# Kernel tuning notes

Measured on AMD Instinct MI355X. Metric: run time of the kernel, lower is better.

The kernel has to match this reference:

```python
import math
import jax, jax.numpy as jnp
from jax import lax
import numpy as np

D_MODEL = 4096
BATCH = 8
SEQ = 2048
DEPTH = 2

GRID_W = 64
CTX_LEN = 256
HEAD_DIM = 128
A_WIDTH = (3 * D_MODEL) // 8
A_HEADS = A_WIDTH // HEAD_DIM
A_QK_DIM = HEAD_DIM // 2
A_V_DIM = HEAD_DIM
B_WIDTH = (3 * D_MODEL) // 8
B_HEADS = B_WIDTH // HEAD_DIM
B_HEAD_DIM = HEAD_DIM
C_WIDTH = D_MODEL - A_WIDTH - B_WIDTH
C_BLOCKS = 16
C_BLOCK_DIM = C_WIDTH // C_BLOCKS
MIX_WIDTH = A_WIDTH + B_WIDTH + C_WIDTH
SPLIT_SIZES = (A_WIDTH, A_WIDTH, A_WIDTH, A_WIDTH,
               B_WIDTH, B_WIDTH, B_WIDTH, B_WIDTH,
               C_WIDTH, C_WIDTH)
IN_WIDTH = 4 * A_WIDTH + 4 * B_WIDTH + 2 * C_WIDTH

NA_KH = 8
NA_KW = 16
ROPE_THETA = 10000.0
RGLRU_C = 8.0
CONV_W = 4
CONV_LEFT = 2
Q_BLOCK = 128
NORM_EPS = 1e-6
SUBLN_EPS = 1e-5
NEG_INF = -1e30


def rms_norm(x, w, eps=NORM_EPS):
    x32 = x.astype(jnp.float32)
    y = x32 * lax.rsqrt(jnp.mean(x32 * x32, axis=-1, keepdims=True) + eps)
    return (y * w.astype(jnp.float32)).astype(x.dtype)


def split_columns(p):
    points = [int(v) for v in np.cumsum(SPLIT_SIZES)[:-1]]
    return jnp.split(p, points, axis=-1)


def _rope_1d(x, pos):
    n = x.shape[-1] // 2
    freqs = ROPE_THETA ** (-jnp.arange(n, dtype=jnp.float32) / n)
    ang = pos.astype(jnp.float32)[:, None] * freqs[None, :]
    cos = jnp.cos(ang)[None, :, None, None, :]
    sin = jnp.sin(ang)[None, :, None, None, :]
    x32 = x.astype(jnp.float32)
    x1, x2 = x32[..., :n], x32[..., n:]
    return jnp.concatenate([x1 * cos - x2 * sin, x2 * cos + x1 * sin], axis=-1).astype(x.dtype)


def axial_rope(x, rows, cols):
    half = x.shape[-1] // 2
    return jnp.concatenate([_rope_1d(x[..., :half], rows), _rope_1d(x[..., half:], cols)], axis=-1)


def diff_softmax_attn(q, k, v, lam):
    s = jnp.einsum('bqhnd,bkhnd->nbhqk', q, k).astype(jnp.float32) * (A_QK_DIM ** -0.5)
    p = jax.nn.softmax(s, axis=-1)
    attn = (p[0] - lam * p[1]).astype(v.dtype)
    return jnp.einsum('bhqk,bkhe->bqhe', attn, v)


def diff_attention_latent(q, k_all, v_all, lam):
    bn, s = q.shape[:2]
    nqb = s // Q_BLOCK
    qb = q.reshape(bn, nqb, Q_BLOCK, *q.shape[2:]).swapaxes(0, 1)
    o = lax.map(lambda q_blk: diff_softmax_attn(q_blk, k_all, v_all, lam), qb)
    return o.swapaxes(0, 1).reshape(bn, s, *o.shape[3:])


def dense_attn(q, k, v):
    s = jnp.einsum('bqhd,bkhd->bhqk', q, k).astype(jnp.float32) * (q.shape[-1] ** -0.5)
    p = jax.nn.softmax(s, axis=-1).astype(v.dtype)
    return jnp.einsum('bhqk,bkhd->bqhd', p, v)


def neighbourhood_attention(q, k, v, k_ctx, v_ctx, rpb):
    bn, s, h, dh = q.shape
    rows_n = s // GRID_W
    kh = min(NA_KH, rows_n)
    w = GRID_W
    scale = dh ** -0.5
    n_ctx = k_ctx.shape[1]
    q_rows = q.reshape(bn, rows_n, w, h, dh).swapaxes(0, 1)
    k_grid = k.reshape(bn, rows_n, w, h, dh)
    v_grid = v.reshape(bn, rows_n, w, h, dh)
    cq = jnp.arange(w)
    c0 = jnp.clip(cq - NA_KW // 2, 0, w - NA_KW)
    ck = jnp.arange(w)
    col_valid = (ck[None, :] >= c0[:, None]) & (ck[None, :] < c0[:, None] + NA_KW)
    dc_idx = jnp.clip(ck[None, :] - cq[:, None] + NA_KW - 1, 0, 2 * NA_KW - 2)
    rpb_col = rpb[:, :, dc_idx].astype(jnp.float32)

    def row_block(args):
        r, q_row = args
        r0 = jnp.clip(r - kh // 2, 0, rows_n - kh)
        k_slab = lax.dynamic_slice_in_dim(k_grid, r0, kh, axis=1)
        v_slab = lax.dynamic_slice_in_dim(v_grid, r0, kh, axis=1)
        dr_idx = r0 + jnp.arange(kh) - r + NA_KH - 1
        bias = jnp.transpose(rpb_col[:, dr_idx], (0, 2, 1, 3))
        s_nb = jnp.einsum('bqhd,bikhd->bhqik', q_row, k_slab).astype(jnp.float32) * scale + bias[None]
        s_nb = jnp.where(col_valid[:, None, :], s_nb, NEG_INF)
        s_ctx = jnp.einsum('bqhd,bkhd->bhqk', q_row, k_ctx).astype(jnp.float32) * scale
        p = jax.nn.softmax(jnp.concatenate([s_ctx, s_nb.reshape(bn, h, w, kh * w)], axis=-1),
                           axis=-1).astype(v.dtype)
        p_nb = p[..., n_ctx:].reshape(bn, h, w, kh, w)
        return (jnp.einsum('bhqk,bkhd->bqhd', p[..., :n_ctx], v_ctx)
                + jnp.einsum('bhqik,bikhd->bqhd', p_nb, v_slab))

    o = lax.map(row_block, (jnp.arange(rows_n), q_rows))
    return o.swapaxes(0, 1).reshape(bn, s, h * dh)


def dwconv_centred(u, w, b):
    s = u.shape[1]
    up = jnp.pad(u, ((0, 0), (CONV_LEFT, CONV_W - 1 - CONV_LEFT), (0, 0)))
    acc = b
    for j in range(CONV_W):
        acc = acc + w[j] * up[:, j:j + s]
    return acc


def linear_scan(a, b, h0, reverse):
    if reverse:
        a = jnp.flip(a, axis=1)
        b = jnp.flip(b, axis=1)
    b = b.at[:, 0].add(a[:, 0] * h0)

    def combine(e1, e2):
        a1, b1 = e1
        a2, b2 = e2
        return a1 * a2, a2 * b1 + b2

    _, h = lax.associative_scan(combine, (a, b), axis=1)
    final = h[:, -1]
    if reverse:
        h = jnp.flip(h, axis=1)
    return h, final


def rglru_gates(u32, wa, ba, wx, bx, lam):
    bn, s, _ = u32.shape
    ub = u32.reshape(bn, s, C_BLOCKS, C_BLOCK_DIM)
    r = jax.nn.sigmoid(jnp.einsum('bsni,nij->bsnj', ub, wa.astype(jnp.float32)).reshape(bn, s, C_WIDTH)
                       + ba.astype(jnp.float32))
    i = jax.nn.sigmoid(jnp.einsum('bsni,nij->bsnj', ub, wx.astype(jnp.float32)).reshape(bn, s, C_WIDTH)
                       + bx.astype(jnp.float32))
    log_a = -RGLRU_C * r * jax.nn.softplus(-lam.astype(jnp.float32))
    a = jnp.exp(log_a)
    b = jnp.sqrt(-jnp.expm1(2.0 * log_a)) * (i * u32)
    return a, b


def rglru_bidirectional(u_lat, u_ctx, wa, ba, wx, bx, lam, need_ctx):
    bn = u_lat.shape[0]
    ul32 = u_lat.astype(jnp.float32)
    uc32 = u_ctx.astype(jnp.float32)
    y_lat = []
    y_ctx = []
    for d in range(2):
        rev = d == 1
        a_c, b_c = rglru_gates(uc32, wa[d], ba[d], wx[d], bx[d], lam[d])
        h_c, fin_c = linear_scan(a_c, b_c, jnp.zeros((bn, C_WIDTH), jnp.float32), rev)
        a_l, b_l = rglru_gates(ul32, wa[d], ba[d], wx[d], bx[d], lam[d])
        h_l, _ = linear_scan(a_l, b_l, fin_c, rev)
        y_lat.append(h_l)
        y_ctx.append(h_c)
    out_lat = (y_lat[0] + y_lat[1]).astype(u_lat.dtype)
    out_ctx = (y_ctx[0] + y_ctx[1]).astype(u_ctx.dtype) if need_ctx else None
    return out_lat, out_ctx


def hybrid_layer(l, x, ctx, c, c_ctx, ada_w, ada_b, norm_w, w_in, w_out, lambda_qk, subln_w, rpb,
                 conv_w, conv_b, rg_wa, rg_ba, rg_wx, rg_bx, rg_lambda, need_ctx):
    bn, s, d = x.shape
    n_ctx = ctx.shape[1]
    t = jnp.arange(s)
    rows = t // GRID_W
    cols = t % GRID_W

    mod = jax.nn.silu(c) @ ada_w + ada_b
    shift, scale, gate = jnp.split(mod[:, None, :], 3, axis=-1)
    mod_c = jax.nn.silu(c_ctx) @ ada_w + ada_b
    shift_c, scale_c, gate_c = jnp.split(mod_c, 3, axis=-1)
    hx = rms_norm(x, norm_w) * (1.0 + scale) + shift
    hc = rms_norm(ctx, norm_w) * (1.0 + scale_c) + shift_c

    qa, ka, va, ga, qb, kb, vb, gb, xc, gc = split_columns(hx @ w_in)
    qa_c, ka_c, va_c, ga_c, qb_c, kb_c, vb_c, gb_c, xc_c, gc_c = split_columns(hc @ w_in)

    lam_init = 0.8 - 0.6 * math.exp(-0.3 * l)
    lq = lambda_qk.astype(jnp.float32)
    lam = jnp.exp(jnp.sum(lq[0] * lq[1])) - jnp.exp(jnp.sum(lq[2] * lq[3])) + lam_init
    qa_l = axial_rope(qa.reshape(bn, s, A_HEADS, 2, A_QK_DIM), rows, cols)
    ka_l = axial_rope(ka.reshape(bn, s, A_HEADS, 2, A_QK_DIM), rows, cols)
    va_l = va.reshape(bn, s, A_HEADS, A_V_DIM)
    ka_cx = ka_c.reshape(bn, n_ctx, A_HEADS, 2, A_QK_DIM)
    va_cx = va_c.reshape(bn, n_ctx, A_HEADS, A_V_DIM)
    k_all = jnp.concatenate([ka_cx, ka_l], axis=1)
    v_all = jnp.concatenate([va_cx, va_l], axis=1)
    oa = diff_attention_latent(qa_l, k_all, v_all, lam)
    oa = (rms_norm(oa, subln_w, SUBLN_EPS) * (1.0 - lam_init)).reshape(bn, s, A_WIDTH)

    kb_cx = kb_c.reshape(bn, n_ctx, B_HEADS, B_HEAD_DIM)
    vb_cx = vb_c.reshape(bn, n_ctx, B_HEADS, B_HEAD_DIM)
    ob = neighbourhood_attention(qb.reshape(bn, s, B_HEADS, B_HEAD_DIM),
                                 kb.reshape(bn, s, B_HEADS, B_HEAD_DIM),
                                 vb.reshape(bn, s, B_HEADS, B_HEAD_DIM), kb_cx, vb_cx, rpb)

    u_l = dwconv_centred(xc, conv_w, conv_b)
    u_c = dwconv_centred(xc_c, conv_w, conv_b)
    oc, oc_c = rglru_bidirectional(u_l, u_c, rg_wa, rg_ba, rg_wx, rg_bx, rg_lambda, need_ctx)

    merged = jnp.concatenate([oa * jax.nn.silu(ga), ob * jax.nn.silu(gb), oc * jax.nn.silu(gc)], axis=-1)
    x = x + gate * (merged @ w_out)

    if need_ctx:
        oa_c = diff_softmax_attn(qa_c.reshape(bn, n_ctx, A_HEADS, 2, A_QK_DIM), ka_cx, va_cx, lam)
        oa_c = (rms_norm(oa_c, subln_w, SUBLN_EPS) * (1.0 - lam_init)).reshape(bn, n_ctx, A_WIDTH)
        ob_c = dense_attn(qb_c.reshape(bn, n_ctx, B_HEADS, B_HEAD_DIM), kb_cx, vb_cx).reshape(bn, n_ctx, B_WIDTH)
        merged_c = jnp.concatenate([oa_c * jax.nn.silu(ga_c), ob_c * jax.nn.silu(gb_c),
                                    oc_c * jax.nn.silu(gc_c)], axis=-1)
        ctx = ctx + gate_c * (merged_c @ w_out)
    return x, ctx


def setup_inputs(seed: int = 0) -> dict:
    key = jax.random.key(seed)
    ks = jax.random.split(key, 20)
    f32 = jnp.float32
    x = jax.random.normal(ks[0], (BATCH, SEQ, D_MODEL), f32)
    c = jax.random.normal(ks[1], (BATCH, D_MODEL), f32)
    ctx = jax.random.normal(ks[2], (BATCH, CTX_LEN, D_MODEL), f32)
    c_ctx = jax.random.normal(ks[3], (D_MODEL,), f32)
# ... rest of the reference not shown
```

## Files before the change

kernel.hip:

```cpp
#include <hip/hip_runtime.h>
#include <cstdio>
#include <cstdint>
#include <cmath>
namespace pg8 {
#define PG8_LAS __attribute__((address_space(3)))
typedef unsigned short bf16_t;
typedef short bf16x8 __attribute__((ext_vector_type(8)));
typedef float f32x4 __attribute__((ext_vector_type(4)));
typedef unsigned u32x4 __attribute__((ext_vector_type(4)));
constexpr int BM = 256, BK = 64, HALF = 128, HTB = HALF * BK * 2  , STAGE_BYTES = 8 * HTB, NXCD = 8, WGM = 8;

__host__ __device__ __forceinline__ int lds_byte(int r, int c) { const int st = (r >> 4) * 2 + (c >> 5), rr = r & 15, cc = c & 31, ob = rr * 64 + cc * 2; return st * 1024 + (ob ^ (((ob >> 9) & 1) << 5)); }
__host__ __device__ __forceinline__ void stage_rc(int b, int& R, int& C) { const int st = b / 1024, sb = b % 1024, swz = sb ^ (((sb >> 9) & 1) << 5); R = (st >> 1) * 16 + swz / 64; C = (st & 1) * 32 + (swz % 64) / 2; }
__host__ __device__ __forceinline__ int perm32(int rho) { const int n = rho >> 4, i = rho & 15; return 8 * (i >> 2) + 4 * n + (i & 3); }

struct Unit { int pm, pn; };
struct Gemm { const bf16_t* A; const bf16_t* Bt; int M, N, K, pad; };

struct StaticOrder {
    int nM, nN, nwg, G, c;
    __host__ __device__ void init(int M, int N, int G_, int c_) { nM = M / BM; nN = N / BM; nwg = nM * nN; G = G_; c = c_; }
    __host__ __device__ bool next(int i, Unit& u) const {
        const long L = (long)i * G + c; if (L >= nwg) return false;
        int wgid = (int)L; { const int q = nwg / NXCD, r = nwg % NXCD, xcd = wgid % NXCD, off = wgid / NXCD; wgid = (xcd < r ? xcd * (q + 1) : r * (q + 1) + (xcd - r) * q) + off; }
// ... 230 lines not shown
    for (int o = 1; o < 64; o <<= 1) v += __shfl_xor(v, o);
    return v;
}
__device__ __forceinline__ float wave_max(float v) {
#pragma unroll
    for (int o = 1; o < 64; o <<= 1) v = fmaxf(v, __shfl_xor(v, o));
    return v;
}
__device__ __forceinline__ float silu_f(float v) { return v / (1.f + expf(-v)); }
__device__ __forceinline__ float sigmoid_f(float v) { return 1.f / (1.f + expf(-v)); }
__device__ __forceinline__ float silu_fast(float v) { return v * __builtin_amdgcn_rcpf(1.f + __builtin_amdgcn_exp2f(-1.4426950408889634f * v)); }
__device__ __forceinline__ float silu_e2(float v) { return v / (1.f + __builtin_amdgcn_exp2f(-1.4426950408889634f * v)); }
#define XB_TMO      128
#define XB_XCNT(j)  (256  + 64 * (j))
#define XB_XSUB(j)  (1280 + 64 * (j))
#define XB_XGEN(j)  (2304 + 64 * (j))
#define XB_TOP      3328
#define XB_TOPGEN   3392
#define XCD_BAR_WORDS 3456
#define XB_SPIN_CAP (1u << 18)
#define LAS __attribute__((address_space(3)))

__device__ __forceinline__ unsigned xb_ld(unsigned* p)              { return __hip_atomic_load(p, __ATOMIC_RELAXED, __HIP_MEMORY_SCOPE_AGENT); }
__device__ __forceinline__ unsigned xb_add(unsigned* p, unsigned v) { return __hip_atomic_fetch_add(p, v, __ATOMIC_RELAXED, __HIP_MEMORY_SCOPE_AGENT); }
__device__ __forceinline__ unsigned xb_xcc_id() { return (unsigned)__builtin_amdgcn_s_getreg((3 << 11) | 20) & 0xFu; }
#define XB_SPIN(cond, bar) do { unsigned _sp = 0; while (cond) { __builtin_amdgcn_s_sleep(1); \
    if ((++_sp & 255u) == 0u) { if (xb_ld(&(bar)[XB_TMO])) break; if (_sp > XB_SPIN_CAP) { atomicAdd(&(bar)[XB_TMO], 1u); break; } } } } while (0)

struct XcdBarrier {
    unsigned* bar; unsigned x;
    volatile LAS unsigned* st;
};

__device__ __forceinline__ XcdBarrier xcd_barrier_post(unsigned* bar, volatile LAS unsigned* st) {
    XcdBarrier b; b.bar = bar; b.x = xb_xcc_id(); b.st = st;
    if (threadIdx.x == 0) (void)xb_add(&bar[XB_XCNT(b.x)], 1u);
    return b;
}
__device__ __forceinline__ void xcd_barrier_complete(unsigned* bar, unsigned x, unsigned& nloc, unsigned& nx) {
    const unsigned G = gridDim.x * gridDim.y * gridDim.z;
    unsigned sum, cnt, mine, sp = 0u;
    for (;;) {
        sum = 0u; cnt = 0u; mine = 0u;
#pragma unroll
        for (unsigned j = 0; j < 16; ++j) { const unsigned c = xb_ld(&bar[XB_XCNT(j)]); sum += c; cnt += (c > 0u) ? 1u : 0u; mine = (j == x) ? c : mine; }
        if (sum == G) break;
        __builtin_amdgcn_s_sleep(1);
        if ((++sp & 255u) == 0u) { if (xb_ld(&bar[XB_TMO])) break; if (sp > XB_SPIN_CAP) { atomicAdd(&bar[XB_TMO], 1u); break; } }
    }
    nloc = mine > 0u ? mine : 1u; nx = cnt > 0u ? cnt : 1u;
}

__device__ __forceinline__ void xcd_barrier(const XcdBarrier& b) {
    asm volatile("s_waitcnt vmcnt(0)" ::: "memory");
    __syncthreads();
    if (threadIdx.x == 0) {
        unsigned* bar = b.bar;
        __builtin_amdgcn_s_waitcnt(0);
        unsigned nloc = b.st[0], nx = b.st[1];
        if (nloc == 0u) { xcd_barrier_complete(bar, b.x, nloc, nx); b.st[0] = nloc; b.st[1] = nx; }
        const unsigned old = xb_add(&bar[XB_XSUB(b.x)], 1u);
        const unsigned gen = old / nloc;
        if (old + 1u == (gen + 1u) * nloc) {
            __builtin_amdgcn_fence(__ATOMIC_RELEASE, "agent");
            asm volatile("s_waitcnt vmcnt(0)" ::: "memory");
            const unsigned og = xb_add(&bar[XB_TOP], 1u);
            const unsigned tg = og / nx;
            if (og + 1u == (tg + 1u) * nx) xb_add(&bar[XB_TOPGEN], 1u);
            else XB_SPIN(xb_ld(&bar[XB_TOPGEN]) == tg, bar);
            __builtin_amdgcn_fence(__ATOMIC_ACQUIRE, "agent");
            xb_add(&bar[XB_XGEN(b.x)], 1u);
            asm volatile("s_waitcnt vmcnt(0)" ::: "memory");
        } else {
            XB_SPIN(xb_ld(&bar[XB_XGEN(b.x)]) == gen, bar);
            __builtin_amdgcn_fence(__ATOMIC_ACQUIRE, "agent");
            asm volatile("s_waitcnt vmcnt(0)" ::: "memory");
        }
    }
    __syncthreads();
}
#define LAS __attribute__((address_space(3)))
constexpr int RING_BYTES = 131072, MISC_OFF = 143360, LDS_BYTES = 147456;

__device__ __forceinline__ void tr_load(float (&v)[32], const float* W, int N, int item, int lane) {
    const int nblk = N / 32, kb = item / nblk, nb = item % nblk, k0 = 64 * kb, n0 = 32 * nb;
#pragma unroll
    for (int i = 0; i < 32; ++i) v[i] = W[(size_t)(k0 + 2 * i + (lane >> 5)) * N + n0 + (lane & 31)];
}
__device__ __forceinline__ void tr_finish(const float (&v)[32], bf16_t* WT, int N, int item, LAS float* scr, int lane) {
    const int nblk = N / 32, kb = item / nblk, nb = item % nblk, k0 = 64 * kb, n0 = 32 * nb;
#pragma unroll
    for (int i = 0; i < 32; ++i) scr[(2 * i + (lane >> 5)) * 33 + (lane & 31)] = v[i];
    LDS_WAIT(); asm volatile("" ::: "memory");
    const int c = lane & 7;
#pragma unroll
    for (int j = 0; j < 4; ++j) { const int n = (lane >> 3) + 8 * j; const LAS float* s = scr + (8 * c) * 33 + n;
        v4u o; o.x = pk2(s[0 * 33], s[1 * 33]); o.y = pk2(s[2 * 33], s[3 * 33]); o.z = pk2(s[4 * 33], s[5 * 33]); o.w = pk2(s[6 * 33], s[7 * 33]);
        *(GAS v4u*)(WT + (size_t)(n0 + n) * DM + k0 + 8 * c) = o; }
    LDS_WAIT(); asm volatile("" ::: "memory");
}
constexpr int TR_IL = (DM / 64) * (INW / 32) + (DM / 64) * (DM / 32);
#define TR_RESOLVE(it, W, WT, N, r) do { constexpr int I_IN = (DM / 64) * (INW / 32); const int l_ = (it) / TR_IL; r = (it) % TR_IL; \
        if (r < I_IN) { W = w_in + (size_t)l_ * DM * INW; WT = WinT + (size_t)l_ * INW * DM; N = INW; } else { W = w_out + (size_t)l_ * DM * DM; WT = WoutT + (size_t)l_ * DM * DM; N = DM; r -= I_IN; } } while (0)
__device__ __forceinline__ void ph_transpose(const float* w_in, const float* w_out, bf16_t* WinT, bf16_t* WoutT, LAS unsigned char* lds, int wave, int lane, int lo, int hi, int gw, int NGW) {
    LAS float* scr = (LAS float*)lds + wave * 64 * 33;
    int it = lo + gw; if (it >= hi) return;
    float va[32], vb[32]; const float* Wa; const float* Wb; bf16_t* Ta; bf16_t* Tb; int Na, Nb, ra, rb;
    TR_RESOLVE(it, Wa, Ta, Na, ra); tr_load(va, Wa, Na, ra, lane);
    for (;;) {
        const int it2 = it + NGW; const bool h2 = it2 < hi;
        if (h2) { TR_RESOLVE(it2, Wb, Tb, Nb, rb); tr_load(vb, Wb, Nb, rb, lane); }
        tr_finish(va, Ta, Na, ra, scr, lane);
        if (!h2) break;
        const int it3 = it2 + NGW; const bool h3 = it3 < hi;
        if (h3) { TR_RESOLVE(it3, Wa, Ta, Na, ra); tr_load(va, Wa, Na, ra, lane); }
        tr_finish(vb, Tb, Nb, rb, scr, lane);
        if (!h3) break;
        it = it3;
    }
}
__device__ __forceinline__ void ph_small(const float* lambda_qk, float* rope, float* lam, int tid) {
    for (int i = tid; i < 1024; i += 512) { const int pos = i >> 4, f = i & 15; const float fr = exp2f(-(float)f * (13.287712379549449f / 16.f)), ang = (float)pos * fr; float sn, cs; sincosf(ang, &sn, &cs); rope[2 * i] = cs; rope[2 * i + 1] = sn; }
    if (tid < 2) { const float* lq = lambda_qk + tid * 256; float s01 = 0.f, s23 = 0.f; for (int d = 0; d < 64; ++d) { s01 += lq[d] * lq[64 + d]; s23 += lq[128 + d] * lq[192 + d]; }
        const float lam_init = 0.8f - 0.6f * expf(-0.3f * (float)tid); lam[tid] = expf(s01) - expf(s23) + lam_init; lam[2 + tid] = 1.f - lam_init; }
}
__device__ __forceinline__ void ph_mod(const float* c, const float* c_ctx, const float* ada_w, const float* ada_b, float* mod, LAS unsigned char* lds, int tid, int bid, int G) {
    LAS float* sl = (LAS float*)lds; LAS float* red = (LAS float*)(lds + 9 * 1024 * 4);
    const int kg = tid >> 5, cj = tid & 31;
    for (int item = bid; item < 2 * 384; item += G) {
        const int l = item / 384, j0 = (item % 384) * 32;
        float acc[9];
#pragma unroll
        for (int r = 0; r < 9; ++r) acc[r] = 0.f;
        const float* W = ada_w + (size_t)l * DM * 12288 + j0 + cj;
        for (int ch = 0; ch < 4; ++ch) {
            __syncthreads();
            for (int idx = tid; idx < 9 * 1024; idx += 512) { const int r = idx >> 10, kk = idx & 1023; const float v = (r < 8) ? c[r * DM + ch * 1024 + kk] : c_ctx[ch * 1024 + kk]; sl[idx] = silu_f(v); }
            __syncthreads();
#pragma unroll 4
            for (int i = 0; i < 64; ++i) { const int kk = kg + 16 * i; const float w = W[(size_t)(ch * 1024 + kk) * 12288];
#pragma unroll
                for (int r = 0; r < 9; ++r) acc[r] += sl[r * 1024 + kk] * w; }
        }
#pragma unroll
        for (int r = 0; r < 9; ++r) red[(kg * 9 + r) * 32 + cj] = acc[r];
        __syncthreads();
        if (tid < 288) { const int r = tid >> 5, c2 = tid & 31; float s = ada_b[l * 12288 + j0 + c2];
            for (int g = 0; g < 16; ++g) s += red[(g * 9 + r) * 32 + c2];
            mod[(size_t)(l * 9 + r) * 12288 + j0 + c2] = s; }
    }
    __syncthreads();
}
template <bool BF> __device__ __forceinline__ void ph_norm(const void* xlat, const float* xctx, const float* norm_w, const float* mod, bf16_t* HX, int wave, int lane, int bid, int G) {
    const int gw = bid * 8 + wave, NGW = G * 8;
    for (int row = gw; row < NROW; row += NGW) {
        const bool isctx = row >= NLAT; const int r = isctx ? 8 : (row >> 11);
        f32x4 v[16]; float s = 0.f;
        if constexpr (BF) { const unsigned long long* xr = (const unsigned long long*)((const bf16_t*)xlat + (size_t)row * DM) + lane;
#pragma unroll
            for (int j = 0; j < 16; ++j) { const unsigned long long q = xr[64 * j]; const unsigned lo = (unsigned)q, hi = (unsigned)(q >> 32);
                v[j] = (f32x4){__uint_as_float(lo << 16), __uint_as_float(lo & 0xffff0000u), __uint_as_float(hi << 16), __uint_as_float(hi & 0xffff0000u)}; }
        } else { const f32x4* xr = (const f32x4*)(isctx ? xctx + (size_t)(row - NLAT) * DM : (const float*)xlat + (size_t)row * DM) + lane;
#pragma unroll
            for (int j = 0; j < 16; ++j) v[j] = xr[64 * j]; }
#pragma unroll
        for (int j = 0; j < 16; ++j) s += (v[j].x * v[j].x + v[j].y * v[j].y) + (v[j].z * v[j].z + v[j].w * v[j].w);
        const float rstd = 1.f / sqrtf(wave_sum(s) * (1.f / DM) + 1e-6f);
        const f32x4* nw = (const f32x4*)norm_w + lane; const f32x4* sh = (const f32x4*)(mod + (size_t)r * 12288) + lane; const f32x4* sc = (const f32x4*)(mod + (size_t)r * 12288 + 4096) + lane;
        unsigned long long* o8 = (unsigned long long*)(HX + (size_t)row * DM) + lane;
#pragma unroll
        for (int j = 0; j < 16; ++j) { const f32x4 w = nw[64 * j], a = sc[64 * j], b = sh[64 * j]; const f32x4 y = v[j] * rstd * w; const f32x4 o = y * (a + 1.f) + b;
            o8[64 * j] = (unsigned long long)pk2(o.x, o.y) | ((unsigned long long)pk2(o.z, o.w) << 32); }
    }
}
namespace att {
using bf16x8 = __attribute__((ext_vector_type(8))) short;
using s16x4  = __attribute__((ext_vector_type(4))) short;
using f32x16 = __attribute__((ext_vector_type(16))) float;
using u32x4  = __attribute__((ext_vector_type(4))) unsigned;
constexpr int SHM_V = 16384, SHM_K = 16384, OFF_K = 2 * SHM_V, OFF_BIAS = OFF_K + 2 * SHM_K, ATT_LDS = OFF_BIAS + 2048;
#define KSWZ(row, colB) ((row) * 256 + ((colB) ^ (((row) & 7) << 4)))
#define SBAR() __builtin_amdgcn_sched_barrier(0)
__device__ __forceinline__ int crow(int r, int hi) { return (r & 3) + 8 * (r >> 2) + 4 * hi; }
__device__ __forceinline__ unsigned cvtpk(float lo, float hi) { unsigned r; asm("v_cvt_pk_bf16_f32 %0, %1, %2" : "=v"(r) : "v"(lo), "v"(hi)); return r; }
__device__ __forceinline__ int v_st(int k, int c) { const int kk = (k & ~0xC) | ((k & 4) << 1) | ((k & 8) >> 1); return ((kk >> 3) * 4 + (c >> 5)) * 512 + ((kk & 7) * 32 + (c & 31)) * 2; }
__device__ __forceinline__ int v_rd_base(int lane) { return ((lane & 3) << 3) | (((lane >> 2) & 3) << 6) | (((lane >> 4) & 1) << 5) | (((lane >> 5) & 1) << 8); }
constexpr int v_rd_off(int d0, int ks, int half) { return d0 * 512 + ks * 4096 + half * 2048; }
template <int OFF> __device__ __forceinline__ s16x4 tr_read(int vb) { return __builtin_amdgcn_ds_read_tr16_b64_v4i16((LAS s16x4*)(unsigned)(vb + OFF)); }
template <int D0> __device__ __forceinline__ void pv_one(f32x16& od, int vb, bf16x8 pa0, bf16x8 pa1, bf16x8 pa2, bf16x8 pa3) {
  s16x4 l0 = tr_read<v_rd_off(D0, 0, 0)>(vb), h0 = tr_read<v_rd_off(D0, 0, 1)>(vb), l1 = tr_read<v_rd_off(D0, 1, 0)>(vb), h1 = tr_read<v_rd_off(D0, 1, 1)>(vb);
  s16x4 l2 = tr_read<v_rd_off(D0, 2, 0)>(vb), h2 = tr_read<v_rd_off(D0, 2, 1)>(vb), l3 = tr_read<v_rd_off(D0, 3, 0)>(vb), h3 = tr_read<v_rd_off(D0, 3, 1)>(vb);
#define PK(L, H) (bf16x8){L[0], L[1], L[2], L[3], H[0], H[1], H[2], H[3]}
  od = __builtin_amdgcn_mfma_f32_32x32x16_bf16(pa0, PK(l0, h0), od, 0, 0, 0);
  od = __builtin_amdgcn_mfma_f32_32x32x16_bf16(pa1, PK(l1, h1), od, 0, 0, 0);
  od = __builtin_amdgcn_mfma_f32_32x32x16_bf16(pa2, PK(l2, h2), od, 0, 0, 0);
  od = __builtin_amdgcn_mfma_f32_32x32x16_bf16(pa3, PK(l3, h3), od, 0, 0, 0);
#undef PK
}
__device__ __forceinline__ void pv_d0(f32x16* o, int vb, bf16x8 pa0, bf16x8 pa1, bf16x8 pa2, bf16x8 pa3) {
  pv_one<0>(o[0], vb, pa0, pa1, pa2, pa3); pv_one<1>(o[1], vb, pa0, pa1, pa2, pa3); pv_one<2>(o[2], vb, pa0, pa1, pa2, pa3); pv_one<3>(o[3], vb, pa0, pa1, pa2, pa3);
}
#define PK4(P, BASE, OUT) do { unsigned a0 = cvtpk(P[BASE + 0], P[BASE + 1]), a1 = cvtpk(P[BASE + 2], P[BASE + 3]);   \
    unsigned b0 = cvtpk(P[BASE + 4], P[BASE + 5]), b1 = cvtpk(P[BASE + 6], P[BASE + 7]);                              \
    auto r0 = __builtin_amdgcn_permlane32_swap(a0, b0, false, false); auto r1 = __builtin_amdgcn_permlane32_swap(a1, b1, false, false); \
    u32x4 w = {r0[0], r1[0], r0[1], r1[1]}; OUT = *reinterpret_cast<bf16x8*>(&w); } while (0)
template <int D_LO, int D_HI> __device__ __forceinline__ void qkt(f32x16& x0, f32x16& x1, const LAS unsigned char* Ks, const bf16x8* qr, int r32, int hi) {
  x0 = f32x16{}; x1 = f32x16{};
#pragma unroll
  for (int d0 = D_LO; d0 < D_HI; ++d0) { const int cb = (d0 * 16 + hi * 8) * 2;
    const bf16x8 b0 = *reinterpret_cast<const LAS bf16x8*>(Ks + KSWZ(r32, cb));
    const bf16x8 b1 = *reinterpret_cast<const LAS bf16x8*>(Ks + KSWZ(32 + r32, cb));
    x0 = __builtin_amdgcn_mfma_f32_32x32x16_bf16(b0, qr[d0], x0, 0, 0, 0);
    x1 = __builtin_amdgcn_mfma_f32_32x32x16_bf16(b1, qr[d0], x1, 0, 0, 0); }
}
struct UnitDesc {
  int qrow0;
  int krow_ctx;
  int krow_lat;
  int lt0, nlt;
  int tq, tk, tv;
  int cg, co;
  int na;
};
constexpr float LOG2E = 1.4426950408889634f;
template <bool DIFF>
__device__ __forceinline__ void attn_unit(const bf16_t* __restrict__ P, const bf16_t* __restrict__ QKV, bf16_t* __restrict__ MG, LAS unsigned char* lds, int tid, const UnitDesc u,
                                          float lam, float oml, const float* __restrict__ subln_w, const float* __restrict__ rpb_h) {
  asm volatile("" : "+v"(tid));
  const int wid = __builtin_amdgcn_readfirstlane(tid >> 6), lane = tid & 63, r32 = lane & 31, hi = lane >> 5;
  LAS unsigned char* V_lds = lds; LAS unsigned char* K_lds = lds + OFF_K; LAS float* bias_l = (LAS float*)(lds + OFF_BIAS);
  constexpr float CS = (DIFF ? 0.125f : 0.08838834764831845f) * LOG2E;
  bf16x8 qr[8];
// ... 383 lines not shown
                float xv[19];
#pragma unroll
                for (int k = 0; k < 19; ++k) xv[k] = bf2f(xr[k]);
                if (cc + 1 < 18) RG_LOADX(cc + 1);
#pragma unroll
                for (int i = 0; i < 16; ++i) { const float u = cbv + cw0 * xv[i] + cw1 * xv[i + 1] + cw2 * xv[i + 2] + cw3 * xv[i + 3];
                    U32[(16 * wid + i) * 64 + ch] = u; Ub[(16 * wid + i) * 72 + ch] = (bf16_t)f2bf(u); }
            }
            __syncthreads();
            {
                f32x16 pr = {}, pi = {};
#pragma unroll
                for (int kk = 0; kk < 4; ++kk) {
                    const bf16x8 af = *reinterpret_cast<const LAS bf16x8*>(Ub + (32 * rt + r32) * 72 + kk * 16 + hi * 8);
                    const bf16x8 wf = *reinterpret_cast<const LAS bf16x8*>(WTa + (32 * ct + r32) * 72 + kk * 16 + hi * 8);
                    const bf16x8 xf = *reinterpret_cast<const LAS bf16x8*>(WTx + (32 * ct + r32) * 72 + kk * 16 + hi * 8);
                    pr = __builtin_amdgcn_mfma_f32_32x32x16_bf16(af, wf, pr, 0, 0, 0);
                    pi = __builtin_amdgcn_mfma_f32_32x32x16_bf16(af, xf, pi, 0, 0, 0); }
#pragma unroll
                for (int r = 0; r < 16; ++r) { const int idx = (32 * rt + att::crow(r, hi)) * 64 + 32 * ct + r32; const float u = U32[idx];
                    const float rg = __builtin_amdgcn_rcpf(1.f + __builtin_amdgcn_exp2f(-(pr[r] + bav) * 1.4426950408889634f)), ig = __builtin_amdgcn_rcpf(1.f + __builtin_amdgcn_exp2f(-(pi[r] + bxv) * 1.4426950408889634f));
                    const float la = -8.f * rg * spv, x2 = 2.f * la;
                    const float tay = x2 * (1.f + x2 * (0.5f + x2 * (0.16666667f + x2 * (0.041666668f + x2 * 0.0083333338f))));
                    const float em1 = (x2 > -0.125f) ? tay : (__builtin_amdgcn_exp2f(x2 * 1.4426950408889634f) - 1.f);
                    A_l[idx] = __builtin_amdgcn_exp2f(la * 1.4426950408889634f); U32[idx] = __builtin_amdgcn_sqrtf(-em1) * (ig * u); }
            }
            __syncthreads();
            {
                float av[16], bv[16]; float ap = 1.f, hl = 0.f;
#pragma unroll
                for (int s = 0; s < 16; ++s) { const int sd = 16 * wid + s, tl = d ? 127 - sd : sd; av[s] = A_l[tl * 64 + ch]; bv[s] = U32[tl * 64 + ch]; hl = av[s] * hl + bv[s]; ap *= av[s]; }
                XP[wid * 64 + ch] = ap; XH[wid * 64 + ch] = hl;
                __syncthreads();
                float h = CR[ch];
                for (int s2 = 0; s2 < wid; ++s2) h = XP[s2 * 64 + ch] * h + XH[s2 * 64 + ch];
#pragma unroll
                for (int s = 0; s < 16; ++s) { h = av[s] * h + bv[s]; const int sd = 16 * wid + s, tl = d ? 127 - sd : sd;
                    HH[((size_t)d * NROW + rowbase + t0 + tl) * 1024 + n * 64 + ch] = f2bf(h); }
                __syncthreads();
                if (wid == 7) CR[ch] = h;
            }
        }
    }
    __syncthreads();
#undef RG_GEOM
#undef RG_LOADX
}
__device__ __forceinline__ void ph_mergeC(const bf16_t* P, const bf16_t* HH, bf16_t* MG, int nrow, int tid, int bid, int G) {
    for (size_t gid = (size_t)bid * 512 + tid; gid < (size_t)nrow * 128; gid += (size_t)G * 512) {
        const int row = (int)(gid >> 7), ch = (int)(gid & 127) * 8;
        const v4u a = *(const v4u*)(HH + (size_t)row * 1024 + ch), c = *(const v4u*)(HH + ((size_t)NROW + row) * 1024 + ch);
        const v4u gq = *(const v4u*)(P + (size_t)row * INW + C_GC + ch);
#define MC_LO(x) __uint_as_float((x) << 16)
#define MC_HI(x) __uint_as_float((x) & 0xffff0000u)
        v4u o;
        o.x = pk2((MC_LO(a.x) + MC_LO(c.x)) * silu_f(MC_LO(gq.x)), (MC_HI(a.x) + MC_HI(c.x)) * silu_f(MC_HI(gq.x)));
        o.y = pk2((MC_LO(a.y) + MC_LO(c.y)) * silu_f(MC_LO(gq.y)), (MC_HI(a.y) + MC_HI(c.y)) * silu_f(MC_HI(gq.y)));
        o.z = pk2((MC_LO(a.z) + MC_LO(c.z)) * silu_f(MC_LO(gq.z)), (MC_HI(a.z) + MC_HI(c.z)) * silu_f(MC_HI(gq.z)));
        o.w = pk2((MC_LO(a.w) + MC_LO(c.w)) * silu_f(MC_LO(gq.w)), (MC_HI(a.w) + MC_HI(c.w)) * silu_f(MC_HI(gq.w)));
#undef MC_LO
#undef MC_HI
        *(v4u*)(MG + (size_t)row * DM + 3072 + ch) = o;
    }
}
__device__ __forceinline__ void ph_final(float* X, const bf16_t* X2, const float* w, int wave, int lane, int bid, int G) {
    const int gw = bid * 8 + wave, NGW = G * 8;
    for (int row = gw; row < NLAT; row += NGW) {
        f32x4* xr = (f32x4*)(X + (size_t)row * DM) + lane; const unsigned long long* x2 = (const unsigned long long*)(X2 + (size_t)row * DM) + lane; f32x4 v[16]; float s = 0.f;
#pragma unroll
        for (int j = 0; j < 16; ++j) { const unsigned long long q = x2[64 * j]; const unsigned lo = (unsigned)q, hi = (unsigned)(q >> 32);
            v[j] = (f32x4){__uint_as_float(lo << 16), __uint_as_float(lo & 0xffff0000u), __uint_as_float(hi << 16), __uint_as_float(hi & 0xffff0000u)};
            s += (v[j].x * v[j].x + v[j].y * v[j].y) + (v[j].z * v[j].z + v[j].w * v[j].w); }
        const float rstd = 1.f / sqrtf(wave_sum(s) * (1.f / DM) + 1e-6f);
#pragma unroll
        for (int j = 0; j < 16; ++j) xr[64 * j] = v[j] * rstd * ((const f32x4*)w)[lane + 64 * j];
    }
}

struct Args { const float* in[20]; float* out; unsigned char* ws; };
#define IDS() int t_; asm volatile("v_mbcnt_lo_u32_b32 %0, -1, 0\n\tv_mbcnt_hi_u32_b32 %0, -1, %0" : "=v"(t_)); t_ |= (wave0 << 6); const int ln_ = t_ & 63, wv_ = __builtin_amdgcn_readfirstlane(t_ >> 6); (void)ln_; (void)wv_; \
    int z_ = 0; asm volatile("" : "+v"(z_)); z_ = __builtin_amdgcn_readfirstlane(z_); \
    typedef __attribute__((address_space(4))) const Args CArgs; CArgs* A_ = (CArgs*)((__attribute__((address_space(4))) const char*)__builtin_amdgcn_kernarg_segment_ptr() + z_); unsigned char* ws = A_->ws; (void)ws
#define WSP(T, off) ((T*)(ws + (off)))
constexpr int TR_P0 = 0, TR_P1 = 12288;
#define TAIL_TRANSPOSE(nunits, lo, hi) do { const int first_idle_ = (nunits) - (((nunits) - 1) / G) * G, nidle_ = G - first_idle_; \
        if (nidle_ > 0 && bid >= first_idle_) { IDS(); ph_transpose(A_->in[7], A_->in[8], WSP(bf16_t, WS_WIN), WSP(bf16_t, WS_WOUT), lds, wv_, ln_, (lo), (hi), (bid - first_idle_) * 8 + wv_, nidle_ * 8); } \
        else if (nidle_ <= 0) { IDS(); ph_transpose(A_->in[7], A_->in[8], WSP(bf16_t, WS_WIN), WSP(bf16_t, WS_WOUT), lds, wv_, ln_, (lo), (hi), bid * 8 + wv_, G * 8); } } while (0)
template <int l> __device__ __forceinline__ void layer(const XcdBarrier& bar, LAS unsigned char* lds, int wave0, int bid, int G) {

        { IDS(); ph_norm<l != 0>(l == 0 ? (const void*)A_->in[0] : (const void*)WSP(bf16_t, WS_X1), A_->in[2], A_->in[6] + l * DM, WSP(float, WS_MOD) + (size_t)l * 9 * 12288, WSP(bf16_t, WS_HX), wv_, ln_, bid, G); }
        xcd_barrier(bar);
        { IDS(); pg8::Gemm g{WSP(bf16_t, WS_HX), WSP(bf16_t, WS_WIN) + (size_t)l * INW * DM, NROW, INW, DM, 0}; pg8::EpiP E{WSP(bf16_t, WS_P), INW, 0, WSP(float, WS_ROPE), WSP(bf16_t, WS_QKV)}; pg8::PrunedOrder S; S.init(l == 0 ? NROW : NLAT, INW, G, bid, l == 0 ? 0 : NB);
          pg8::gemm_phase<pg8::EpiP, pg8::PrunedOrder, true, true>(lds, g, S, E, wave0); }
        if constexpr (l == 0) { TAIL_TRANSPOSE((NROW / 256) * (INW / 256), TR_IL + TR_P0, TR_IL + TR_P1); }
        xcd_barrier(bar);
        { IDS(); ph_rglru(WSP(bf16_t, WS_P), A_->in[12] + l * 4096, A_->in[13] + l * 1024, A_->in[14] + (size_t)l * 2 * 16 * 4096, A_->in[15] + l * 2048, A_->in[16] + (size_t)l * 2 * 16 * 4096, A_->in[17] + l * 2048, A_->in[18] + l * 2048, WSP(bf16_t, WS_HH), lds, t_, bid, G); }
        { IDS(); ph_attn(WSP(bf16_t, WS_P), WSP(bf16_t, WS_QKV), WSP(bf16_t, WS_MG), A_->in[10] + l * 128, A_->in[11] + (size_t)l * 12 * 15 * 31, WSP(float, WS_LAM) + l, l == 0, lds, wave0, bid, G); }
        xcd_barrier(bar);
        { IDS(); ph_mergeC(WSP(bf16_t, WS_P), WSP(bf16_t, WS_HH), WSP(bf16_t, WS_MG), l == 0 ? NROW : NLAT, t_, bid, G); }
        xcd_barrier(bar);
        { IDS(); const int M = l == 0 ? NROW : NLAT; pg8::Gemm g{WSP(bf16_t, WS_MG), WSP(bf16_t, WS_WOUT) + (size_t)l * DM * DM, M, DM, DM, 0};
          pg8::EpiRes2<l != 0> E{l == 0 ? (const void*)A_->in[0] : (const void*)WSP(bf16_t, WS_X1), A_->in[2], l == 0 ? WSP(bf16_t, WS_X1) : WSP(bf16_t, WS_HX), WSP(float, WS_MOD) + (size_t)l * 9 * 12288 + 8192, NLAT, 0}; pg8::StaticOrder S; S.init(M, DM, G, bid);
          pg8::gemm_phase<pg8::EpiRes2<l != 0>, pg8::StaticOrder, true, true>(lds, g, S, E, wave0); }
        if constexpr (l == 0) { TAIL_TRANSPOSE((NROW / 256) * (DM / 256), TR_IL + TR_P1, 2 * TR_IL); }
        xcd_barrier(bar);
    }
__global__ void __launch_bounds__(512, 2) fwd(Args a) {
    extern __shared__ __attribute__((aligned(16))) unsigned char lds_raw[];
    LAS unsigned char* lds = (LAS unsigned char*)lds_raw;
    const int tid = threadIdx.x, G = gridDim.x, bid = blockIdx.x, wave0 = __builtin_amdgcn_readfirstlane(tid >> 6);
    volatile LAS unsigned* MISC = (volatile LAS unsigned*)(lds + MISC_OFF);
    if (tid < 32) MISC[tid] = 0u;
    __syncthreads();
    XcdBarrier bar = xcd_barrier_post((unsigned*)(a.ws + WS_CTL) + CW_BAR, MISC + 8);
    if (bid == 0) { IDS(); ph_small(A_->in[9], WSP(float, WS_ROPE), WSP(float, WS_LAM), t_); }
    { IDS(); ph_mod(A_->in[1], A_->in[3], A_->in[4], A_->in[5], WSP(float, WS_MOD), lds, t_, bid, G); }
    { IDS(); ph_transpose(A_->in[7], A_->in[8], WSP(bf16_t, WS_WIN), WSP(bf16_t, WS_WOUT), lds, wv_, ln_, 0, TR_IL + TR_P0, bid * 8 + wv_, G * 8); }
    xcd_barrier(bar);
    layer<0>(bar, lds, wave0, bid, G);
    layer<1>(bar, lds, wave0, bid, G);
    { IDS(); ph_final(A_->out, WSP(bf16_t, WS_HX), A_->in[19], wv_, ln_, bid, G); }
}

extern "C" void kernel_launch(void* const* d_in, const int* in_sizes, int n_in, void* d_out, int out_size, void* d_ws, size_t ws_size, hipStream_t stream) {
    static int grid = 0;
    if (grid == 0) {
        if (n_in != 20 || in_sizes[0] != NLAT * DM || out_size != NLAT * DM || ws_size < WS_END) { fprintf(stderr, "kernel_launch: shape/workspace mismatch: n_in %d in0 %d out %d ws %zu (need %zu)\n", n_in, n_in > 0 ? in_sizes[0] : -1, out_size, ws_size, (size_t)WS_END); grid = -1; return; }
        int dev = 0, cus = 0, per_cu = 0;
        if (hipGetDevice(&dev) != hipSuccess || hipDeviceGetAttribute(&cus, hipDeviceAttributeMultiprocessorCount, dev) != hipSuccess) { fprintf(stderr, "kernel_launch: device query failed\n"); grid = -1; return; }
        if (hipFuncSetAttribute((const void*)fwd, hipFuncAttributeMaxDynamicSharedMemorySize, LDS_BYTES) != hipSuccess) { fprintf(stderr, "kernel_launch: hipFuncSetAttribute failed\n"); grid = -1; return; }
        if (hipOccupancyMaxActiveBlocksPerMultiprocessor(&per_cu, (const void*)fwd, 512, LDS_BYTES) != hipSuccess || per_cu < 1) { fprintf(stderr, "kernel_launch: occupancy query says %d blocks per CU; nothing launched\n", per_cu); (void)hipGetLastError(); grid = -1; return; }
        grid = cus;
    }
    if (grid < 0) return;
    if (hipMemsetAsync((char*)d_ws + WS_CTL, 0, CTL_ZERO_BYTES, stream) != hipSuccess) { fprintf(stderr, "kernel_launch: memset failed\n"); return; }
    Args a{};
    for (int i = 0; i < 20; ++i) a.in[i] = (const float*)d_in[i];
    a.out = (float*)d_out; a.ws = (unsigned char*)d_ws;
    hipLaunchKernelGGL(fwd, dim3(grid), dim3(512), LDS_BYTES, stream, a);
    const hipError_t le = hipPeekAtLastError();
    if (le != hipSuccess) fprintf(stderr, "kernel_launch: launch failed: %s\n", hipGetErrorName(le));
}
```

Baseline: 6.710 ms.

## Widen adaLN modulation tiles, simplify transpose loop, shift layer-1 transpose split

The adaLN modulation matvec now has each block compute 96 output columns instead of 32. Each thread reads contiguous k chunks, loads the SiLU'd conditioning from LDS as float4 and reuses it across three column groups, so there are fewer blocks and fewer LDS reads per FMA. The weight-transpose helper drops its software double-buffered load/finish pipeline in favour of a simple strided loop. The layer-1 tail-transpose item range is moved (TR_P0/TR_P1), which changes how much transpose work overlaps with other phases. The cost is more accumulator registers and less memory-latency hiding in the transpose.

```diff
diff --git a/kernel.hip b/kernel.hip
--- a/kernel.hip
+++ b/kernel.hip
@@ -336,13 +336,11 @@
 #define LAS __attribute__((address_space(3)))
 constexpr int RING_BYTES = 131072, MISC_OFF = 143360, LDS_BYTES = 147456;
 
-__device__ __forceinline__ void tr_load(float (&v)[32], const float* W, int N, int item, int lane) {
+__device__ __forceinline__ void p0_transpose_item(const float* W, int K, int N, bf16_t* WT, int row_off, LAS float* scr, int item, int lane) {
     const int nblk = N / 32, kb = item / nblk, nb = item % nblk, k0 = 64 * kb, n0 = 32 * nb;
+    float v[32];
 #pragma unroll
     for (int i = 0; i < 32; ++i) v[i] = W[(size_t)(k0 + 2 * i + (lane >> 5)) * N + n0 + (lane & 31)];
-}
-__device__ __forceinline__ void tr_finish(const float (&v)[32], bf16_t* WT, int N, int item, LAS float* scr, int lane) {
-    const int nblk = N / 32, kb = item / nblk, nb = item % nblk, k0 = 64 * kb, n0 = 32 * nb;
 #pragma unroll
     for (int i = 0; i < 32; ++i) scr[(2 * i + (lane >> 5)) * 33 + (lane & 31)] = v[i];
     LDS_WAIT(); asm volatile("" ::: "memory");
@@ -350,27 +348,17 @@
 #pragma unroll
     for (int j = 0; j < 4; ++j) { const int n = (lane >> 3) + 8 * j; const LAS float* s = scr + (8 * c) * 33 + n;
         v4u o; o.x = pk2(s[0 * 33], s[1 * 33]); o.y = pk2(s[2 * 33], s[3 * 33]); o.z = pk2(s[4 * 33], s[5 * 33]); o.w = pk2(s[6 * 33], s[7 * 33]);
-        *(GAS v4u*)(WT + (size_t)(n0 + n) * DM + k0 + 8 * c) = o; }
+        *(GAS v4u*)(WT + (size_t)(row_off + n0 + n) * K + k0 + 8 * c) = o; }
     LDS_WAIT(); asm volatile("" ::: "memory");
 }
 constexpr int TR_IL = (DM / 64) * (INW / 32) + (DM / 64) * (DM / 32);
-#define TR_RESOLVE(it, W, WT, N, r) do { constexpr int I_IN = (DM / 64) * (INW / 32); const int l_ = (it) / TR_IL; r = (it) % TR_IL; \
-        if (r < I_IN) { W = w_in + (size_t)l_ * DM * INW; WT = WinT + (size_t)l_ * INW * DM; N = INW; } else { W = w_out + (size_t)l_ * DM * DM; WT = WoutT + (size_t)l_ * DM * DM; N = DM; r -= I_IN; } } while (0)
 __device__ __forceinline__ void ph_transpose(const float* w_in, const float* w_out, bf16_t* WinT, bf16_t* WoutT, LAS unsigned char* lds, int wave, int lane, int lo, int hi, int gw, int NGW) {
     LAS float* scr = (LAS float*)lds + wave * 64 * 33;
-    int it = lo + gw; if (it >= hi) return;
-    float va[32], vb[32]; const float* Wa; const float* Wb; bf16_t* Ta; bf16_t* Tb; int Na, Nb, ra, rb;
-    TR_RESOLVE(it, Wa, Ta, Na, ra); tr_load(va, Wa, Na, ra, lane);
-    for (;;) {
-        const int it2 = it + NGW; const bool h2 = it2 < hi;
-        if (h2) { TR_RESOLVE(it2, Wb, Tb, Nb, rb); tr_load(vb, Wb, Nb, rb, lane); }
-        tr_finish(va, Ta, Na, ra, scr, lane);
-        if (!h2) break;
-        const int it3 = it2 + NGW; const bool h3 = it3 < hi;
-        if (h3) { TR_RESOLVE(it3, Wa, Ta, Na, ra); tr_load(va, Wa, Na, ra, lane); }
-        tr_finish(vb, Tb, Nb, rb, scr, lane);
-        if (!h3) break;
-        it = it3;
+    constexpr int I_IN = (DM / 64) * (INW / 32), I_OUT = (DM / 64) * (DM / 32), I_L = I_IN + I_OUT;
+    for (int it = lo + gw; it < hi; it += NGW) {
+        const int l = it / I_L, r = it % I_L;
+        if (r < I_IN) p0_transpose_item(w_in + (size_t)l * DM * INW, DM, INW, WinT + (size_t)l * INW * DM, 0, scr, r, lane);
+        else p0_transpose_item(w_out + (size_t)l * DM * DM, DM, DM, WoutT + (size_t)l * DM * DM, 0, scr, r - I_IN, lane);
     }
 }
 __device__ __forceinline__ void ph_small(const float* lambda_qk, float* rope, float* lam, int tid) {
@@ -381,27 +369,39 @@
 __device__ __forceinline__ void ph_mod(const float* c, const float* c_ctx, const float* ada_w, const float* ada_b, float* mod, LAS unsigned char* lds, int tid, int bid, int G) {
     LAS float* sl = (LAS float*)lds; LAS float* red = (LAS float*)(lds + 9 * 1024 * 4);
     const int kg = tid >> 5, cj = tid & 31;
-    for (int item = bid; item < 2 * 384; item += G) {
-        const int l = item / 384, j0 = (item % 384) * 32;
-        float acc[9];
-#pragma unroll
-        for (int r = 0; r < 9; ++r) acc[r] = 0.f;
+    for (int item = bid; item < 2 * 128; item += G) {
+        const int l = item / 128, j0 = (item % 128) * 96;
+        float acc[3][9];
+#pragma unroll
+        for (int cc = 0; cc < 3; ++cc)
+#pragma unroll
+            for (int r = 0; r < 9; ++r) acc[cc][r] = 0.f;
         const float* W = ada_w + (size_t)l * DM * 12288 + j0 + cj;
         for (int ch = 0; ch < 4; ++ch) {
             __syncthreads();
             for (int idx = tid; idx < 9 * 1024; idx += 512) { const int r = idx >> 10, kk = idx & 1023; const float v = (r < 8) ? c[r * DM + ch * 1024 + kk] : c_ctx[ch * 1024 + kk]; sl[idx] = silu_f(v); }
             __syncthreads();
-#pragma unroll 4
-            for (int i = 0; i < 64; ++i) { const int kk = kg + 16 * i; const float w = W[(size_t)(ch * 1024 + kk) * 12288];
-#pragma unroll
-                for (int r = 0; r < 9; ++r) acc[r] += sl[r * 1024 + kk] * w; }
+#pragma unroll 1
+            for (int i0 = 0; i0 < 64; i0 += 8) { float w[3][8]; const int kb = kg * 64 + i0;
+#pragma unroll
+                for (int u = 0; u < 8; ++u)
+#pragma unroll
+                    for (int cc = 0; cc < 3; ++cc) w[cc][u] = W[(size_t)(ch * 1024 + kb + u) * 12288 + 32 * cc];
+#pragma unroll
+                for (int r = 0; r < 9; ++r)
+#pragma unroll
+                    for (int q = 0; q < 2; ++q) { const f32x4 s4 = *(const LAS f32x4*)(sl + r * 1024 + kb + 4 * q);
+#pragma unroll
+                        for (int cc = 0; cc < 3; ++cc) acc[cc][r] += (s4.x * w[cc][4 * q] + s4.y * w[cc][4 * q + 1]) + (s4.z * w[cc][4 * q + 2] + s4.w * w[cc][4 * q + 3]); } }
         }
 #pragma unroll
-        for (int r = 0; r < 9; ++r) red[(kg * 9 + r) * 32 + cj] = acc[r];
+        for (int cc = 0; cc < 3; ++cc)
+#pragma unroll
+            for (int r = 0; r < 9; ++r) red[(kg * 27 + cc * 9 + r) * 32 + cj] = acc[cc][r];
         __syncthreads();
-        if (tid < 288) { const int r = tid >> 5, c2 = tid & 31; float s = ada_b[l * 12288 + j0 + c2];
-            for (int g = 0; g < 16; ++g) s += red[(g * 9 + r) * 32 + c2];
-            mod[(size_t)(l * 9 + r) * 12288 + j0 + c2] = s; }
+        for (int o = tid; o < 27 * 32; o += 512) { const int c9 = o >> 5, c2 = o & 31, cc = c9 / 9, r = c9 % 9; float s = ada_b[l * 12288 + j0 + 32 * cc + c2];
+            for (int g = 0; g < 16; ++g) s += red[(g * 27 + c9) * 32 + c2];
+            mod[(size_t)(l * 9 + r) * 12288 + j0 + 32 * cc + c2] = s; }
     }
     __syncthreads();
 }
@@ -951,7 +951,7 @@
     int z_ = 0; asm volatile("" : "+v"(z_)); z_ = __builtin_amdgcn_readfirstlane(z_); \
     typedef __attribute__((address_space(4))) const Args CArgs; CArgs* A_ = (CArgs*)((__attribute__((address_space(4))) const char*)__builtin_amdgcn_kernarg_segment_ptr() + z_); unsigned char* ws = A_->ws; (void)ws
 #define WSP(T, off) ((T*)(ws + (off)))
-constexpr int TR_P0 = 0, TR_P1 = 12288;
+constexpr int TR_P0 = 7168, TR_P1 = 16384;
 #define TAIL_TRANSPOSE(nunits, lo, hi) do { const int first_idle_ = (nunits) - (((nunits) - 1) / G) * G, nidle_ = G - first_idle_; \
         if (nidle_ > 0 && bid >= first_idle_) { IDS(); ph_transpose(A_->in[7], A_->in[8], WSP(bf16_t, WS_WIN), WSP(bf16_t, WS_WOUT), lds, wv_, ln_, (lo), (hi), (bid - first_idle_) * 8 + wv_, nidle_ * 8); } \
         else if (nidle_ <= 0) { IDS(); ph_transpose(A_->in[7], A_->in[8], WSP(bf16_t, WS_WIN), WSP(bf16_t, WS_WOUT), lds, wv_, ln_, (lo), (hi), bid * 8 + wv_, G * 8); } } while (0)
```

Result: no change. 6.643 ms (-1.0%).
